# Performance work log

Hardware: AMD Instinct MI355X
Metric: run time of the kernel (lower is better)

## Reference

```python
"""Hybrid decoder trunk (2 layers) with Hymba-style parallel head groups.

Each layer: RMSNorm -> ONE combined input projection whose columns are partitioned
among three causal token mixers running in parallel on the same normalised input:
  A) multi-head latent attention (low-rank compressed q and kv, decoupled rotary key),
  B) differential attention (two softmax maps per head, difference weights the values,
     learned lambda, per-head RMSNorm scaled by (1 - lambda_init)),
  C) sliding-window (128) grouped-query attention with learned per-head sinks, in banded
     128-position blocks.
Head-group outputs are concatenated and passed through ONE output projection, added to the
residual; then RMSNorm -> dense SwiGLU FFN -> residual. A single T5 relative-position bias
table (32 causal log buckets x heads of B and C) is shared by both layers. 16 learned meta
tokens are prepended (positions 0..15) in a leading 128-slot block (slots 16..127 are
masked padding), so real tokens start exactly on a block boundary; they are dropped at the end.

Inputs: x (BATCH, SEQ, D_MODEL) float32 plus parameters (see setup_inputs).
Output: (BATCH, SEQ, D_MODEL).
"""
import math
import jax, jax.numpy as jnp
from jax import lax

D_MODEL = 1024
BATCH = 4
SEQ = 8192
DEPTH = 2

N_META = 16
BLK = 128
META_BLK = BLK

MLA_HEADS = 6
MLA_Q_RANK = 256
MLA_KV_RANK = 128
MLA_NOPE = 64
MLA_ROPE = 32
MLA_V = 64
ROPE_THETA = 10000.0

DIFF_HEADS = 4
DIFF_QK = 32
DIFF_V = 2 * DIFF_QK

SWA_HEADS = 6
SWA_KV_HEADS = 2
SWA_HD = 64
WINDOW = 128

REL_BUCKETS = 32
REL_MAX_DIST = 128
N_BIAS_HEADS = DIFF_HEADS + SWA_HEADS

D_FF = -(-(8 * D_MODEL) // (3 * 256)) * 256
NEG_INF = -1e30

IN_WIDTHS = (MLA_Q_RANK, MLA_KV_RANK, MLA_ROPE,
             DIFF_HEADS * 2 * DIFF_QK, DIFF_HEADS * 2 * DIFF_QK, DIFF_HEADS * DIFF_V,
             SWA_HEADS * SWA_HD, SWA_KV_HEADS * SWA_HD, SWA_KV_HEADS * SWA_HD)
D_IN = sum(IN_WIDTHS)
IN_OFFSETS = tuple(sum(IN_WIDTHS[:i + 1]) for i in range(len(IN_WIDTHS) - 1))
D_MIX = MLA_HEADS * MLA_V + DIFF_HEADS * DIFF_V + SWA_HEADS * SWA_HD


def rms_norm(x, g, eps=1e-6):
    xf = x.astype(jnp.float32)
    y = xf * lax.rsqrt(jnp.mean(xf * xf, axis=-1, keepdims=True) + eps)
    return (y * g.astype(jnp.float32)).astype(x.dtype)


def rotate(x, cos, sin):
    x1, x2 = jnp.split(x, 2, axis=-1)
    return jnp.concatenate([x1 * cos - x2 * sin, x2 * cos + x1 * sin], axis=-1)


def t5_bucket(q_pos, k_pos):
    """Causal T5 bucket of distance n = q_pos - k_pos >= 0."""
    n = jnp.maximum(q_pos - k_pos, 0)
    max_exact = REL_BUCKETS // 2
    nf = jnp.maximum(n, max_exact).astype(jnp.float32)
    large = max_exact + (jnp.log(nf / max_exact) / math.log(REL_MAX_DIST / max_exact)
                         * (REL_BUCKETS - max_exact)).astype(jnp.int32)
    large = jnp.minimum(large, REL_BUCKETS - 1)
    return jnp.where(n < max_exact, n, large)


def masked_softmax(logits, mask):
    z = jnp.where(mask, logits.astype(jnp.float32), NEG_INF)
    return jax.nn.softmax(z, axis=-1)


def mla_mixer(c_q, c_kv, k_rope, q_norm, w_qb, kv_norm, w_kvb, cos, sin, idx, valid):
    B, L, _ = c_q.shape
    q = (rms_norm(c_q, q_norm) @ w_qb).reshape(B, L, MLA_HEADS, MLA_NOPE + MLA_ROPE)
    q_nope = q[..., :MLA_NOPE]
    q_rot = rotate(q[..., MLA_NOPE:], cos[None, :, None], sin[None, :, None])
    kv = (rms_norm(c_kv, kv_norm) @ w_kvb).reshape(B, L, MLA_HEADS, MLA_NOPE + MLA_V)
    k_nope, v = kv[..., :MLA_NOPE], kv[..., MLA_NOPE:]
    k_rot = rotate(k_rope, cos[None], sin[None])
    scale = (MLA_NOPE + MLA_ROPE) ** -0.5

    def one_block(i):
        s = i * BLK
        qn = lax.dynamic_slice_in_dim(q_nope, s, BLK, axis=1)
        qr = lax.dynamic_slice_in_dim(q_rot, s, BLK, axis=1)
        logits = (jnp.einsum('bqhd,bkhd->bhqk', qn, k_nope)
                  + jnp.einsum('bqhd,bkd->bhqk', qr, k_rot)) * scale
        q_idx = s + jnp.arange(BLK)
        mask = (idx[None, :] <= q_idx[:, None]) & valid[None, :]
        p = masked_softmax(logits, mask).astype(v.dtype)
        return jnp.einsum('bhqk,bkhd->bqhd', p, v)

    out = lax.map(one_block, jnp.arange(L // BLK))
    return out.transpose(1, 0, 2, 3, 4).reshape(B, L, MLA_HEADS * MLA_V)


def diff_mixer(q, k, v, lam_p, sub_g, lam_init, bias_tab, pos, idx, valid):
    B, L, _ = q.shape
    q = q.reshape(B, L, DIFF_HEADS, 2, DIFF_QK)
    k = k.reshape(B, L, DIFF_HEADS, 2, DIFF_QK)
    v = v.reshape(B, L, DIFF_HEADS, DIFF_V)
    lp = lam_p.astype(jnp.float32)
    lam = jnp.exp(jnp.sum(lp[0] * lp[1])) - jnp.exp(jnp.sum(lp[2] * lp[3])) + lam_init
    scale = DIFF_QK ** -0.5

    def one_block(i):
        s = i * BLK
        qb = lax.dynamic_slice_in_dim(q, s, BLK, axis=1)
        q_idx = s + jnp.arange(BLK)
        q_pos = lax.dynamic_slice_in_dim(pos, s, BLK)
        bias = bias_tab[t5_bucket(q_pos[:, None], pos[None, :])]
        bias = bias.transpose(2, 0, 1).astype(jnp.float32)
        logits = jnp.einsum('bqhcd,bkhcd->bchqk', qb, k).astype(jnp.float32) * scale + bias[None, None]
        mask = (idx[None, :] <= q_idx[:, None]) & valid[None, :]
        p = masked_softmax(logits, mask)
        attn = (p[:, 0] - lam * p[:, 1]).astype(v.dtype)
        return jnp.einsum('bhqk,bkhd->bqhd', attn, v)

    out = lax.map(one_block, jnp.arange(L // BLK))
    out = out.transpose(1, 0, 2, 3, 4).reshape(B, L, DIFF_HEADS, DIFF_V)
    out = rms_norm(out, sub_g) * (1.0 - lam_init)
    return out.reshape(B, L, DIFF_HEADS * DIFF_V)


def swa_mixer(q, k, v, sinks, bias_tab, pos, real):
    B, L, _ = q.shape
    nb = L // BLK
    G, R = SWA_KV_HEADS, SWA_HEADS // SWA_KV_HEADS
    qb = q.reshape(B, nb, BLK, G, R, SWA_HD)
    kb = k.reshape(B, nb, BLK, G, SWA_HD)
    vb = v.reshape(B, nb, BLK, G, SWA_HD)

    def band(t, meta):
        prev = jnp.concatenate([t[:, :1], t[:, :-1]], axis=1)
        meta_b = jnp.broadcast_to(meta[:, None], (B, nb) + meta.shape[1:])
        return jnp.concatenate([meta_b, prev, t], axis=2)

    keys = band(kb, k.reshape(B, L, G, SWA_HD)[:, :N_META])
    vals = band(vb, v.reshape(B, L, G, SWA_HD)[:, :N_META])
    K = N_META + 2 * BLK
    blk = jnp.arange(nb)
    ar = jnp.arange(BLK)
    q_idx = blk[:, None] * BLK + ar[None, :]
    prev_idx = jnp.maximum(blk - 1, 0)[:, None] * BLK + ar[None, :]
    k_idx = jnp.concatenate([jnp.broadcast_to(jnp.arange(N_META), (nb, N_META)), prev_idx, q_idx], axis=1)
    in_band = jnp.arange(K) >= N_META
    q_pos, k_pos = pos[q_idx], pos[k_idx]
    causal = k_idx[:, None, :] <= q_idx[:, :, None]
    window_ok = (q_pos[:, :, None] - k_pos[:, None, :]) < WINDOW
    mask = causal & jnp.where(in_band[None, None, :], real[k_idx][:, None, :] & window_ok, True)
    bias = bias_tab[t5_bucket(q_pos[:, :, None], k_pos[:, None, :])]
    bias = bias.transpose(0, 3, 1, 2).reshape(nb, G, R, BLK, K).astype(jnp.float32)
    logits = jnp.einsum('bnqgrd,bnkgd->bngrqk', qb, keys).astype(jnp.float32) * (SWA_HD ** -0.5) + bias[None]
    logits = jnp.where(mask[None, :, None, None], logits, NEG_INF)
    sink = sinks.astype(jnp.float32).reshape(G, R)[None, None, :, :, None, None]
    m = jnp.maximum(jnp.max(logits, axis=-1, keepdims=True), sink)
    p = jnp.exp(logits - m)
    p = p / (jnp.sum(p, axis=-1, keepdims=True) + jnp.exp(sink - m))
    out = jnp.einsum('bngrqk,bnkgd->bnqgrd', p.astype(v.dtype), vals)
    return out.reshape(B, L, SWA_HEADS * SWA_HD)


def setup_inputs(seed: int = 0) -> dict:
    key = jax.random.key(seed)
    ks = jax.random.split(key, 20)
    n = jax.random.normal
    f32 = jnp.float32
    return {
        "x": n(ks[0], (BATCH, SEQ, D_MODEL), f32),
        "meta_tokens": n(ks[1], (N_META, D_MODEL), f32),
        "rel_bias": 0.5 * n(ks[2], (REL_BUCKETS, N_BIAS_HEADS), f32),
        "attn_norm": 1.0 + 0.02 * n(ks[3], (DEPTH, D_MODEL), f32),
        "w_in": n(ks[4], (DEPTH, D_MODEL, D_IN), f32) * D_MODEL ** -0.5,
        "mla_q_norm": 1.0 + 0.02 * n(ks[5], (DEPTH, MLA_Q_RANK), f32),
        "mla_w_qb": n(ks[6], (DEPTH, MLA_Q_RANK, MLA_HEADS * (MLA_NOPE + MLA_ROPE)), f32) * MLA_Q_RANK ** -0.5,
        "mla_kv_norm": 1.0 + 0.02 * n(ks[7], (DEPTH, MLA_KV_RANK), f32),
        "mla_w_kvb": n(ks[8], (DEPTH, MLA_KV_RANK, MLA_HEADS * (MLA_NOPE + MLA_V)), f32) * MLA_KV_RANK ** -0.5,
        "diff_lambda": 0.1 * n(ks[9], (DEPTH, 4, DIFF_QK), f32),
        "diff_subln": 1.0 + 0.02 * n(ks[10], (DEPTH, DIFF_V), f32),
        "swa_sinks": n(ks[11], (DEPTH, SWA_HEADS), f32),
        "w_out": n(ks[12], (DEPTH, D_MIX, D_MODEL), f32) * D_MIX ** -0.5,
        "ffn_norm": 1.0 + 0.02 * n(ks[13], (DEPTH, D_MODEL), f32),
        "w_gate": n(ks[14], (DEPTH, D_MODEL, D_FF), f32) * D_MODEL ** -0.5,
        "w_up": n(ks[15], (DEPTH, D_MODEL, D_FF), f32) * D_MODEL ** -0.5,
        "w_down": n(ks[16], (DEPTH, D_FF, D_MODEL), f32) * D_FF ** -0.5,
        "final_norm": 1.0 + 0.02 * n(ks[17], (D_MODEL,), f32),
    }


def reference(x, meta_tokens, rel_bias, attn_norm, w_in, mla_q_norm, mla_w_qb, mla_kv_norm, mla_w_kvb,
              diff_lambda, diff_subln, swa_sinks, w_out, ffn_norm, w_gate, w_up, w_down, final_norm):
    B = x.shape[0]
    meta = jnp.broadcast_to(meta_tokens.astype(x.dtype)[None], (B, N_META, D_MODEL))
    pad = jnp.zeros((B, META_BLK - N_META, D_MODEL), x.dtype)
    h = jnp.concatenate([meta, pad, x], axis=1)
    L = h.shape[1]
    idx = jnp.arange(L)
    real = idx >= META_BLK
    valid = real | (idx < N_META)
    pos = jnp.where(real, idx - META_BLK + N_META, jnp.minimum(idx, N_META - 1))
    inv_freq = ROPE_THETA ** (-jnp.arange(0, MLA_ROPE, 2, dtype=jnp.float32) / MLA_ROPE)
    ang = pos.astype(jnp.float32)[:, None] * inv_freq[None, :]
    cos, sin = jnp.cos(ang).astype(x.dtype), jnp.sin(ang).astype(x.dtype)
    bias_b, bias_c = rel_bias[:, :DIFF_HEADS], rel_bias[:, DIFF_HEADS:]

    for l in range(DEPTH):
        hn = rms_norm(h, attn_norm[l])
        proj = hn @ w_in[l]
        c_q, c_kv, k_rope, dq, dk, dv, sq, sk, sv = jnp.split(proj, IN_OFFSETS, axis=-1)
        y_a = mla_mixer(c_q, c_kv, k_rope, mla_q_norm[l], mla_w_qb[l], mla_kv_norm[l], mla_w_kvb[l],
                        cos, sin, idx, valid)
        lam_init = 0.8 - 0.6 * math.exp(-0.3 * l)
        y_b = diff_mixer(dq, dk, dv, diff_lambda[l], diff_subln[l], lam_init, bias_b, pos, idx, valid)
        y_c = swa_mixer(sq, sk, sv, swa_sinks[l], bias_c, pos, real)
        h = h + jnp.concatenate([y_a, y_b, y_c], axis=-1) @ w_out[l]
        hn = rms_norm(h, ffn_norm[l])
        h = h + (jax.nn.silu(hn @ w_gate[l]) * (hn @ w_up[l])) @ w_down[l]

    h = rms_norm(h, final_norm)
    return h[:, META_BLK:]
```

## Files before the change

kernel.hip:

```cpp
#include <hip/hip_runtime.h>
#include <hip/hip_cooperative_groups.h>
#include <cstdio>
#include <cstdint>
namespace cg = cooperative_groups;

typedef unsigned short bf16_t;
typedef short bf16x8 __attribute__((ext_vector_type(8)));
typedef float f32x4 __attribute__((ext_vector_type(4)));
typedef float f32x16 __attribute__((ext_vector_type(16)));
typedef unsigned u32x2 __attribute__((ext_vector_type(2)));
typedef unsigned u32x4 __attribute__((ext_vector_type(4)));
#define LAS __attribute__((address_space(3)))
typedef LAS unsigned char* ldsp_t;

constexpr int DM = 1024, SEQ = 8192, E = 8256  , NREAL = 32768, ROWS = 33024  ;
constexpr int DFF = 2816, N_IN = 2048, N_GU = 5632;
constexpr float LOG2E = 1.4426950408889634f;
constexpr float QSC_A = 0.10206207261596575f * LOG2E;
constexpr float QSC_D = 0.17677669529663687f * LOG2E;
constexpr float QSC_S = 0.125f * LOG2E;
constexpr float NEG = -1e30f;

constexpr size_t WS_CTL = 0;
constexpr size_t WS_ROPE = 4096;
// ... 12 lines not shown
constexpr size_t WS_KA = WS_QA + 4ull * 6 * E * 96 * 2;
constexpr size_t WS_VTA = WS_KA + 4ull * 6 * E * 96 * 2;
constexpr size_t WS_QD = WS_VTA + 4ull * 6 * 64 * E * 2;
constexpr size_t WS_KD = WS_QD + 4ull * 4 * E * 64 * 2;
constexpr size_t WS_VTD = WS_KD + 4ull * 4 * E * 64 * 2;
constexpr size_t WS_QS = WS_VTD + 4ull * 4 * 64 * E * 2;
constexpr size_t WS_KS = WS_QS + 4ull * 6 * E * 64 * 2;
constexpr size_t WS_VTS = WS_KS + 4ull * 2 * E * 64 * 2;
constexpr size_t WS_ATT_END = WS_VTS + 4ull * 2 * 64 * E * 2;
constexpr size_t WS_ACT = WS_ATT;
constexpr size_t WS_ACT_END = WS_ACT + (size_t)ROWS * DFF * 2;
constexpr size_t WS_END = WS_ATT_END > WS_ACT_END ? WS_ATT_END : WS_ACT_END;
static_assert(WS_END <= 512ull * 1024 * 1024, "workspace too large");
static_assert(WS_WIN % 256 == 0 && WS_H % 256 == 0 && WS_ATT % 256 == 0, "alignment");

constexpr int LDS_BYTES = 131072 + 2048;
constexpr int RS_OFF = 131072;
constexpr int SLOT_OFF = 131072 + 1024;

#ifndef EN
#define EN 0xFFFF
#endif
extern __shared__ __attribute__((aligned(16))) unsigned char lds_raw[];

struct Params {
  const float *x, *meta, *rel_bias, *attn_norm, *w_in, *q_norm, *w_qb, *kv_norm, *w_kvb, *dlam, *subln, *sinks, *w_out, *ffn_norm,
      *w_gate, *w_up, *w_down, *final_norm;
  float* out; unsigned char* ws;
};

__device__ const unsigned char T5B[129] = {0, 1, 2, 3, 4, 5, 6, 7, 8, 9, 10, 11, 12, 13, 14, 15, 16, 16, 16, 17, 17, 18, 18, 18, 19, 19, 19, 20, 20, 20, 20, 21, 21, 21, 21, 22, 22, 22, 22, 22, 23, 23, 23, 23, 23, 23, 24, 24, 24, 24, 24, 24, 25, 25, 25, 25, 25, 25, 25, 26, 26, 26, 26, 26, 26, 26, 26, 27, 27, 27, 27, 27, 27, 27, 27, 27, 27, 28, 28, 28, 28, 28, 28, 28, 28, 28, 28, 29, 29, 29, 29, 29, 29, 29, 29, 29, 29, 29, 29, 30, 30, 30, 30, 30, 30, 30, 30, 30, 30, 30, 30, 30, 30, 31, 31, 31, 31, 31, 31, 31, 31, 31, 31, 31, 31, 31, 31, 31, 31};
__device__ const float INVF[16] = {0x1.0000000000000p+0f, 0x1.1feb340000000p-1f, 0x1.43d1360000000p-2f, 0x1.6c310e0000000p-3f, 0x1.99999a0000000p-4f, 0x1.ccab860000000p-5f, 0x1.030dc40000000p-5f, 0x1.235a720000000p-6f, 0x1.47ae140000000p-7f, 0x1.7089380000000p-8f, 0x1.9e7c6e0000000p-9f, 0x1.d22a500000000p-10f, 0x1.0624de0000000p-10f, 0x1.26d42c0000000p-11f, 0x1.4b96be0000000p-12f, 0x1.74eea60000000p-13f};

__device__ __forceinline__ unsigned cvt_pk_bf16(float lo, float hi) { unsigned r; asm("v_cvt_pk_bf16_f32 %0, %1, %2" : "=v"(r) : "v"(lo), "v"(hi)); return r; }
__device__ __forceinline__ int launder(int x) { asm volatile("" : "+v"(x)); return x; }
__device__ __forceinline__ int ltid() { return launder((int)threadIdx.x); }
__device__ __forceinline__ float bf2f(unsigned short b) { return __uint_as_float(((unsigned)b) << 16); }
__device__ __forceinline__ unsigned short f2bf(float f) { return (unsigned short)(cvt_pk_bf16(f, f) & 0xffffu); }
__device__ __forceinline__ void store4bf(bf16_t* p, f32x4 v) { u32x2 w; w.x = cvt_pk_bf16(v[0], v[1]); w.y = cvt_pk_bf16(v[2], v[3]); *(u32x2*)p = w; }
__device__ __forceinline__ bool row_be(int r, int& b, int& e) {
  if (r < NREAL) { b = r >> 13; e = 64 + (r & 8191); return true; }
  const int m = r - NREAL; b = (m >> 4) & 3; e = m & 15; return m < 64;
}
__device__ __forceinline__ int pos_of_e(int e) { return e >= 64 ? e - 48 : e; }
__device__ __forceinline__ float wave_sum(float v) {
  v += __shfl_xor(v, 32); v += __shfl_xor(v, 16); v += __shfl_xor(v, 8); v += __shfl_xor(v, 4); v += __shfl_xor(v, 2); v += __shfl_xor(v, 1); return v;
}

constexpr int BM = 256, BK = 64, HALF = 128, HTB = HALF * BK * 2, NXCD = 8, WGM = 8;
__device__ __forceinline__ int lds_byte(int r, int c) { const int st = (r >> 4) * 2 + (c >> 5), rr = r & 15, cc = c & 31, ob = rr * 64 + cc * 2; return st * 1024 + (ob ^ (((ob >> 9) & 1) << 5)); }
__device__ __forceinline__ void stage_rc(int b, int& R, int& C) { const int st = b / 1024, sb = b % 1024, swz = sb ^ (((sb >> 9) & 1) << 5); R = (st >> 1) * 16 + swz / 64; C = (st & 1) * 32 + (swz % 64) / 2; }

__device__ __forceinline__ bool tile_order(int nM, int nN, long L, int& pm, int& pn) {
  const int nwg = nM * nN; if (L >= nwg) return false;
  int wgid = (int)L; { const int q = nwg / NXCD, r = nwg % NXCD, xcd = wgid % NXCD, off = wgid / NXCD; wgid = (xcd < r ? xcd * (q + 1) : r * (q + 1) + (xcd - r) * q) + off; }
  const int nig = WGM * nN, gid = wgid / nig, fm = gid * WGM, gsz = (nM - fm) < WGM ? (nM - fm) : WGM;
  pm = fm + ((wgid % nig) % gsz); pn = (wgid % nig) / gsz; return true;
}

#define G_SA(b, h) (lds_raw + ((b) * 2 + (h)) * HTB)
#define G_SB(b, h) (lds_raw + (4 + (b) * 2 + (h)) * HTB)
#define G_STAGE(P, BASE, LD, br, kt) do { const char* _gp = (const char*)((BASE) + (size_t)(br) * (LD) + (size_t)(kt) * BK); \
    _Pragma("unroll") for (int _i = 0; _i < 2; ++_i) \
      __builtin_amdgcn_global_load_lds((const unsigned*)(_gp + off_##BASE[_i]), (unsigned*)((P) + tid * 16 + _i * 8192), 16, 0, 0); } while (0)
#define G_LDA(dst, b, h) _Pragma("unroll") for (int m = 0; m < 4; ++m) _Pragma("unroll") for (int k = 0; k < 2; ++k) \
    dst[m][k] = *reinterpret_cast<const bf16x8*>(G_SA(b, h) + lds_byte(wr * 64 + m * 16 + fr, k * 32 + fq * 8))
#define G_LDB(dst, b, h) _Pragma("unroll") for (int n = 0; n < 2; ++n) _Pragma("unroll") for (int k = 0; k < 2; ++k) \
// ... 195 lines not shown
  for (int i = 0; i < 4; ++i) gv[i] = *(const f32x4*)(g + lane * 4 + 256 * i);
  for (int row = gw; row < ROWS; row += nw) {
    const float* p = row < NREAL ? x + (size_t)row * DM : meta + (size_t)((row - NREAL) & 15) * DM; const bool live = row < NREAL + 64;
    p += lane * 4; f32x4 v[4]; float ss = 0.f;
#pragma unroll
    for (int i = 0; i < 4; ++i) { v[i] = live ? *(const f32x4*)(p + 256 * i) : (f32x4){0.f, 0.f, 0.f, 0.f}; ss += v[i][0] * v[i][0] + v[i][1] * v[i][1] + v[i][2] * v[i][2] + v[i][3] * v[i][3]; }
    ss = wave_sum(ss); const float rs = rsqrtf(ss * (1.0f / 1024.0f) + 1e-6f);
    float* hq = H + (size_t)row * DM + lane * 4; bf16_t* q = HN + (size_t)row * DM + lane * 4;
#pragma unroll
    for (int i = 0; i < 4; ++i) { *(f32x4*)(hq + 256 * i) = v[i]; store4bf(q + 256 * i, v[i] * rs * gv[i]); }
  }
}
__device__ __forceinline__ void final_phase(const float* H, const float* g, float* out) {
  const int lane = ltid() & 63, gw = blockIdx.x * 8 + (ltid() >> 6), nw = gridDim.x * 8;
  f32x4 gv[4];
#pragma unroll
  for (int i = 0; i < 4; ++i) gv[i] = *(const f32x4*)(g + lane * 4 + 256 * i);
  for (int row = gw; row < NREAL; row += nw) {
    const float* p = H + (size_t)row * DM + lane * 4; f32x4 v[4]; float ss = 0.f;
#pragma unroll
    for (int i = 0; i < 4; ++i) { v[i] = *(const f32x4*)(p + 256 * i); ss += v[i][0] * v[i][0] + v[i][1] * v[i][1] + v[i][2] * v[i][2] + v[i][3] * v[i][3]; }
    ss = wave_sum(ss); const float rs = rsqrtf(ss * (1.0f / 1024.0f) + 1e-6f);
    float* q = out + (size_t)row * DM + lane * 4;
#pragma unroll
    for (int i = 0; i < 4; ++i) *(f32x4*)(q + 256 * i) = v[i] * rs * gv[i];
  }
}

__device__ __forceinline__ int rowmap(int id, int n) { return id == 0 ? n : id == 1 ? (n < 416 ? n : n + 96) : id == 2 ? ((n >> 7) * 256 + (n & 127)) : ((n >> 7) * 256 + 128 + (n & 127)); }
__device__ __forceinline__ void wt_job(const float* __restrict__ W, int K, int N, bf16_t* __restrict__ Wt, int ldo, int mapid, const float* __restrict__ gain, int rot) {
  LAS float* tile = (LAS float*)lds_raw;
  const int tid = ltid(), ntk = K / 64, ntn = N / 32, tot = ntk * ntn;
  const int vb = (blockIdx.x + rot) % gridDim.x;
  for (int t = vb; t < tot; t += gridDim.x) {
    const int k0 = (t % ntk) * 64, n0 = (t / ntk) * 32;
    { const int n = tid & 31, kk = tid >> 5;
#pragma unroll
      for (int i = 0; i < 4; ++i) { const int k = kk + 16 * i; float v = W[(size_t)(k0 + k) * N + n0 + n]; if (gain) v *= gain[k0 + k]; tile[n * 65 + k] = v; } }
    __syncthreads();
    if (tid < 256) { const int n = tid >> 3, kc = tid & 7; LAS const float* s = tile + n * 65 + kc * 8; u32x4 w;
      w.x = cvt_pk_bf16(s[0], s[1]); w.y = cvt_pk_bf16(s[2], s[3]); w.z = cvt_pk_bf16(s[4], s[5]); w.w = cvt_pk_bf16(s[6], s[7]);
      *(u32x4*)(Wt + (size_t)rowmap(mapid, n0 + n) * ldo + k0 + kc * 8) = w; }
    __syncthreads();
  }
}
__device__ __forceinline__ void zero_rows(bf16_t* p, int rows, int rowelems, int ld) {
  const int cpr = rowelems / 8, tot = rows * cpr;
  for (int i = blockIdx.x * 512 + ltid(); i < tot; i += gridDim.x * 512) { const int r = i / cpr, c = i % cpr; *(u32x4*)(p + (size_t)r * ld + c * 8) = (u32x4){0u, 0u, 0u, 0u}; }
}

__device__ __forceinline__ void prologue(const Params& P) {
  unsigned char* ws = P.ws; const int tid = ltid();
  if (blockIdx.x == 0 && tid < 64) {
    unsigned* ctl = (unsigned*)(ws + WS_CTL);
    if (tid < 8) ctl[tid] = 0u;
#pragma unroll
    for (int l = 0; l < 2; ++l) {
      const float* lp = P.dlam + l * 128; float v = tid < 32 ? lp[tid] * lp[32 + tid] : lp[64 + tid - 32] * lp[96 + tid - 32];
      v += __shfl_xor(v, 16); v += __shfl_xor(v, 8); v += __shfl_xor(v, 4); v += __shfl_xor(v, 2); v += __shfl_xor(v, 1);
      const float s01 = __shfl(v, 0), s23 = __shfl(v, 32); const float li = l == 0 ? 0.2f : 0.35550906f;
      if (tid == 0) ((float*)ctl)[8 + l] = __expf(s01) - __expf(s23) + li;
    }
  }
  { float2* rope = (float2*)(ws + WS_ROPE);
    for (int i = blockIdx.x * 512 + tid; i < 8208 * 16; i += gridDim.x * 512) { const float ang = (float)(i >> 4) * INVF[i & 15]; float s, c; sincosf(ang, &s, &c); rope[i] = make_float2(c, s); } }
  for (int l = 0; l < 2; ++l) {
    bf16_t* win = (bf16_t*)(ws + WS_WIN) + (size_t)l * N_IN * 1024; bf16_t* wqb = (bf16_t*)(ws + WS_WQB) + (size_t)l * 768 * 256; bf16_t* wkvb = (bf16_t*)(ws + WS_WKVB) + (size_t)l * 768 * 256;
    wt_job(P.w_in + (size_t)l * 1024 * 1824, 1024, 1824, win, 1024, 1, nullptr, 0);
    wt_job(P.w_gate + (size_t)l * 1024 * DFF, 1024, DFF, (bf16_t*)(ws + WS_WGU) + (size_t)l * N_GU * 1024, 1024, 2, nullptr, 144);
    wt_job(P.w_up + (size_t)l * 1024 * DFF, 1024, DFF, (bf16_t*)(ws + WS_WGU) + (size_t)l * N_GU * 1024, 1024, 3, nullptr, 16);
    wt_job(P.w_down + (size_t)l * DFF * 1024, DFF, 1024, (bf16_t*)(ws + WS_WDN) + (size_t)l * 1024 * DFF, DFF, 0, nullptr, 144);
    wt_job(P.w_out + (size_t)l * 1024 * 1024, 1024, 1024, (bf16_t*)(ws + WS_WOUT) + (size_t)l * 1024 * 1024, 1024, 0, nullptr, 16);
    wt_job(P.w_qb + (size_t)l * 256 * 576, 256, 576, wqb, 256, 0, P.q_norm + l * 256, 16);
    wt_job(P.w_kvb + (size_t)l * 128 * 768, 128, 768, wkvb, 256, 0, P.kv_norm + l * 128, 88);
    zero_rows(win + 416 * 1024, 96, 1024, 1024); zero_rows(win + 1920 * 1024, 128, 1024, 1024);
    zero_rows(wqb + 576 * 256, 192, 256, 256); zero_rows(wkvb + 128, 768, 128, 256);
  }
  zero_rows((bf16_t*)(ws + WS_KA) + 16 * 96, 24, 48 * 96, E * 96); zero_rows((bf16_t*)(ws + WS_VTA) + 16, 24 * 64, 48, E);
  zero_rows((bf16_t*)(ws + WS_KD) + 16 * 64, 16, 48 * 64, E * 64); zero_rows((bf16_t*)(ws + WS_VTD) + 16, 16 * 64, 48, E);
  zero_rows((bf16_t*)(ws + WS_KS) + 16 * 64, 8, 48 * 64, E * 64); zero_rows((bf16_t*)(ws + WS_VTS) + 16, 8 * 64, 48, E);
  init_phase(P.x, P.meta, P.attn_norm, (float*)(ws + WS_H), (bf16_t*)(ws + WS_HN));
}

struct SM { float m, l; f32x16 o0, o1; };

__device__ __forceinline__ float max3f(float a, float b, float c) { float r; asm("v_max3_f32 %0, %1, %2, %3" : "=v"(r) : "v"(a), "v"(b), "v"(c)); return r; }

__device__ __forceinline__ void softmax_core(f32x16& s0, f32x16& s1, SM& st, ldsp_t vb, int hh, int r) {
  float zmax = max3f(s0[0], s0[1], s0[2]);
#pragma unroll
  for (int k = 0; k < 6; ++k) zmax = max3f(zmax, s0[3 + 2 * k], s0[4 + 2 * k]);
  zmax = max3f(zmax, s0[15], s1[0]);
#pragma unroll
  for (int k = 0; k < 7; ++k) zmax = max3f(zmax, s1[1 + 2 * k], s1[2 + 2 * k]);
  zmax = fmaxf(zmax, s1[15]);
  zmax = fmaxf(zmax, __shfl_xor(zmax, 32));
  const float mn = fmaxf(st.m, zmax), alpha = __builtin_amdgcn_exp2f(st.m - mn); st.m = mn;
  float ls = 0.f;
#pragma unroll
  for (int i = 0; i < 16; ++i) { s0[i] = __builtin_amdgcn_exp2f(s0[i] - mn); s1[i] = __builtin_amdgcn_exp2f(s1[i] - mn); ls += s0[i] + s1[i]; }
  st.l = st.l * alpha + ls;
#pragma unroll
  for (int i = 0; i < 16; ++i) { st.o0[i] *= alpha; st.o1[i] *= alpha; }
  bf16x8 pf[2][2];
#pragma unroll
  for (int s2 = 0; s2 < 2; ++s2) {
    u32x4 w0, w1;
    w0.x = cvt_pk_bf16(s0[8 * s2 + 0], s0[8 * s2 + 1]); w0.y = cvt_pk_bf16(s0[8 * s2 + 2], s0[8 * s2 + 3]); w0.z = cvt_pk_bf16(s0[8 * s2 + 4], s0[8 * s2 + 5]); w0.w = cvt_pk_bf16(s0[8 * s2 + 6], s0[8 * s2 + 7]);
    w1.x = cvt_pk_bf16(s1[8 * s2 + 0], s1[8 * s2 + 1]); w1.y = cvt_pk_bf16(s1[8 * s2 + 2], s1[8 * s2 + 3]); w1.z = cvt_pk_bf16(s1[8 * s2 + 4], s1[8 * s2 + 5]); w1.w = cvt_pk_bf16(s1[8 * s2 + 6], s1[8 * s2 + 7]);
    pf[0][s2] = __builtin_bit_cast(bf16x8, w0); pf[1][s2] = __builtin_bit_cast(bf16x8, w1);
  }
#pragma unroll
  for (int kb = 0; kb < 2; ++kb)
#pragma unroll
    for (int s2 = 0; s2 < 2; ++s2) {
      const bf16x8 a0 = *(LAS const bf16x8*)(vb + r * 144 + (kb * 32 + s2 * 16 + hh * 8) * 2);
      const bf16x8 a1 = *(LAS const bf16x8*)(vb + (32 + r) * 144 + (kb * 32 + s2 * 16 + hh * 8) * 2);
      st.o0 = __builtin_amdgcn_mfma_f32_32x32x16_bf16(a0, pf[kb][s2], st.o0, 0, 0, 0);
      st.o1 = __builtin_amdgcn_mfma_f32_32x32x16_bf16(a1, pf[kb][s2], st.o1, 0, 0, 0);
    }
  __builtin_amdgcn_sched_group_barrier(0x100, 4, 1);
  __builtin_amdgcn_sched_group_barrier(0x8, 2, 1); __builtin_amdgcn_sched_group_barrier(0x100, 2, 1);
  __builtin_amdgcn_sched_group_barrier(0x8, 2, 1); __builtin_amdgcn_sched_group_barrier(0x100, 2, 1);
  __builtin_amdgcn_sched_group_barrier(0x8, 4, 1);
}

template <int MODE, bool lookup, int MK>
__device__ __forceinline__ void softmax_pv(f32x16& s0, f32x16& s1, SM& st, ldsp_t vb, LAS const float* tab, int t, int e_q, int posq, int hh, int r, bool mask_rt) {
  const bool need_mask = MK == 1 || (MK == 2 && mask_rt);
  const int ekb = 64 * t + 8 * hh, koff = t == 0 ? 0 : 48, klim = t == 0 ? 16 : 0x7fffffff;
  if (MODE != 0) {
    if (lookup) {
#pragma unroll
      for (int i = 0; i < 16; ++i) { const int ek = ekb + (i & 7) + 16 * (i >> 3); int n0 = posq - (ek - koff), n1 = n0 - 32; n0 = min(max(n0, 0), 128); n1 = min(max(n1, 0), 128); s0[i] += tab[n0]; s1[i] += tab[n1]; }
    }
  }
  if (need_mask) {
#pragma unroll
    for (int i = 0; i < 16; ++i) { const int ek0 = ekb + (i & 7) + 16 * (i >> 3), ek1 = ek0 + 32;
      const bool v0 = (ek0 <= e_q) && (ek0 < klim) && (MODE != 2 || t == 0 || (e_q - ek0 < 128));
      const bool v1 = (ek1 <= e_q) && (ek1 < klim) && (MODE != 2 || t == 0 || (e_q - ek1 < 128));
      s0[i] = v0 ? s0[i] : NEG; s1[i] = v1 ? s1[i] : NEG; }
  }
  softmax_core(s0, s1, st, vb, hh, r);
}

template <int MODE>
__device__ __forceinline__ void attn_item(const Params& P, int layer, int b, int h, int map, int qb) {
  constexpr int DK = MODE == 0 ? 96 : (MODE == 1 ? 32 : 64), KLD = MODE == 0 ? 96 : 64, NST = DK / 16, KSTR = DK * 2 + 16, CPR = DK / 8, KBUF = 64 * KSTR, VBUF = 64 * 144;
  constexpr int NKC = 64 * CPR, NLK = (NKC + 511) / 512;
  unsigned char* ws = P.ws;
  const int tid = ltid(), w = tid >> 6, lane = tid & 63, r = lane & 31, hh = lane >> 5;
  const ldsp_t lds = (ldsp_t)lds_raw;
  LAS float* tab = (LAS float*)(lds + 2 * KBUF + 2 * VBUF);
  const bf16_t *qp, *kp, *vp; int bcol = 0;
  if (MODE == 0) { qp = (const bf16_t*)(ws + WS_QA) + (size_t)(b * 6 + h) * E * 96; kp = (const bf16_t*)(ws + WS_KA) + (size_t)(b * 6 + h) * E * 96; vp = (const bf16_t*)(ws + WS_VTA) + (size_t)(b * 6 + h) * 64 * E; }
  else if (MODE == 1) { qp = (const bf16_t*)(ws + WS_QD) + (size_t)(b * 4 + h) * E * 64 + map * 32; kp = (const bf16_t*)(ws + WS_KD) + (size_t)(b * 4 + h) * E * 64 + map * 32; vp = (const bf16_t*)(ws + WS_VTD) + (size_t)(b * 4 + h) * 64 * E; bcol = h; }
  else { const int g = h / 3; qp = (const bf16_t*)(ws + WS_QS) + (size_t)(b * 6 + h) * E * 64; kp = (const bf16_t*)(ws + WS_KS) + (size_t)(b * 2 + g) * E * 64; vp = (const bf16_t*)(ws + WS_VTS) + (size_t)(b * 2 + g) * 64 * E; bcol = 4 + h; }
  const bool meta = qb < 0;
  const int eq0 = meta ? 0 : 64 + 256 * qb + 32 * w, e_q = eq0 + r;
  const bool active = !meta || w == 0, qvalid = !meta || (w == 0 && r < 16);
  const int posq = pos_of_e(e_q);
  if (MODE != 0) { if (tid < 129) tab[tid] = P.rel_bias[T5B[tid] * 10 + bcol] * LOG2E; }
  bf16x8 qf[NST];
#pragma unroll
  for (int s = 0; s < NST; ++s) qf[s] = qvalid ? *(const bf16x8*)(qp + (size_t)e_q * KLD + s * 16 + hh * 8) : (bf16x8){0, 0, 0, 0, 0, 0, 0, 0};
  int tstart = 1, ntl;
  if (meta) ntl = 1; else if (MODE == 2) { tstart = max(1, 4 * qb - 1); ntl = 4 * qb + 6 - tstart; } else ntl = 4 * qb + 5;
  SM sa;
  sa.m = NEG; sa.l = 0.f;
#pragma unroll
  for (int i = 0; i < 16; ++i) { sa.o0[i] = 0.f; sa.o1[i] = 0.f; }
  if (MODE == 2) { sa.m = P.sinks[layer * 6 + h] * LOG2E; sa.l = hh == 0 ? 1.f : 0.f; }
  float cfar = 0.f; if (MODE == 1) cfar = P.rel_bias[31 * 10 + bcol] * LOG2E;
  u32x4 stK[NLK], stV;
  auto issueK = [&](int t) {
#pragma unroll
    for (int u = 0; u < NLK; ++u) { const int c = tid + 512 * u; if (c < NKC) { const int row = c / CPR, cc = c % CPR; stK[u] = *(const u32x4*)(kp + (size_t)(64 * t + row) * KLD + cc * 8); } }
  };
  auto issueV = [&](int t) { const int row = tid >> 3, cc = tid & 7; stV = *(const u32x4*)(vp + (size_t)row * E + 64 * t + cc * 8); };
  auto commitK = [&](int bufi) {
#pragma unroll
    for (int u = 0; u < NLK; ++u) { const int c = tid + 512 * u; if (c < NKC) { const int row = c / CPR, cc = c % CPR; *(LAS u32x4*)(lds + bufi * KBUF + row * KSTR + cc * 16) = stK[u]; } }
  };
  auto commitV = [&](int bufi) { const int row = tid >> 3, cc = tid & 7; *(LAS u32x4*)(lds + 2 * KBUF + bufi * VBUF + row * 144 + cc * 16) = stV; };
  auto tile_of = [&](int i) { return i == 0 ? 0 : tstart + i - 1; };
  auto skipf = [&](int t) { bool sk = !active; if (t > 0) { if (64 * t > eq0 + 31) sk = true; if (MODE == 2 && eq0 - (64 * t + 63) >= 128) sk = true; } return sk; };
  const int pr = (r & 0x13) | ((r & 4) << 1) | ((r & 8) >> 1);
  auto lookf = [&](int t) { return MODE != 0 && (t == 0 || MODE == 2 || (eq0 - (64 * t + 63) < 128)); };
  auto qk = [&](f32x16& s0, f32x16& s1, int bufi, int t) {
    const ldsp_t kbuf = lds + bufi * KBUF;
    const float init = (MODE == 1 && !lookf(t)) ? cfar : 0.f;
#pragma unroll
    for (int q = 0; q < 16; ++q) { s0[q] = init; s1[q] = init; }
#pragma unroll
    for (int s = 0; s < NST; ++s) {
      const bf16x8 a0 = *(LAS const bf16x8*)(kbuf + pr * KSTR + s * 32 + hh * 16);
      const bf16x8 a1 = *(LAS const bf16x8*)(kbuf + (32 + pr) * KSTR + s * 32 + hh * 16);
      s0 = __builtin_amdgcn_mfma_f32_32x32x16_bf16(a0, qf[s], s0, 0, 0, 0);
      s1 = __builtin_amdgcn_mfma_f32_32x32x16_bf16(a1, qf[s], s1, 0, 0, 0);
    }
    __builtin_amdgcn_sched_group_barrier(0x100, 4, 0);
#pragma unroll
    for (int s = 0; s < NST - 2; ++s) { __builtin_amdgcn_sched_group_barrier(0x8, 2, 0); __builtin_amdgcn_sched_group_barrier(0x100, 2, 0); }
    __builtin_amdgcn_sched_group_barrier(0x8, 4, 0);
  };
  issueK(0); issueV(0); commitK(0); commitV(0);
  if (ntl > 1) { issueK(tile_of(1)); commitK(1); }
  __syncthreads();
  f32x16 sA0, sA1, sB0, sB1;
  if (!skipf(0)) qk(sA0, sA1, 0, 0);
  __syncthreads();
#define ATT_STEP(i, C0, C1, N0, N1) { \
    const int t = tile_of(i); const bool has1 = (i) + 1 < ntl, has2 = (i) + 2 < ntl; const int tn = has1 ? tile_of((i) + 1) : 0; \
    if (has2) issueK(tile_of((i) + 2)); if (has1) issueV(tn); \
    const bool sk = skipf(t), skn = !has1 || skipf(tn); \
    const bool need_mask = t == 0 || (64 * t + 63 > eq0) || (MODE == 2 && (eq0 + 31 - 64 * t >= 128)); \
    const bool lookup = lookf(t); \
    const ldsp_t vbuf = lds + 2 * KBUF + ((i) & 1) * VBUF; \
    if (!skn) qk(N0, N1, ((i) + 1) & 1, tn); \
    if (!sk) { \
      if (MODE == 0) softmax_pv<MODE, false, 2>(C0, C1, sa, vbuf, tab, t, e_q, posq, hh, r, need_mask); \
      else if (MODE == 2) softmax_pv<MODE, true, 2>(C0, C1, sa, vbuf, tab, t, e_q, posq, hh, r, need_mask); \
      else if (need_mask) softmax_pv<MODE, true, 1>(C0, C1, sa, vbuf, tab, t, e_q, posq, hh, r, true); \
      else if (lookup) softmax_pv<MODE, true, 0>(C0, C1, sa, vbuf, tab, t, e_q, posq, hh, r, false); \
      else softmax_pv<MODE, false, 0>(C0, C1, sa, vbuf, tab, t, e_q, posq, hh, r, false); } \
    if (has2) commitK((i) & 1); if (has1) commitV(((i) + 1) & 1); \
    __syncthreads(); }
  for (int i = 0; i < ntl; i += 2) {
    ATT_STEP(i, sA0, sA1, sB0, sB1)
    if (i + 1 < ntl) ATT_STEP(i + 1, sB0, sB1, sA0, sA1)
  }
#undef ATT_STEP
  const float la = sa.l + __shfl_xor(sa.l, 32), ia = 1.0f / la;
  if (qvalid) {
    const int row = meta ? NREAL + 16 * b + e_q : b * SEQ + (e_q - 64);
    if (MODE == 1) {
      float* yp = (float*)(ws + WS_DTMP) + ((size_t)map * ROWS + row) * 256 + h * 64 + 4 * hh;
#pragma unroll
      for (int g = 0; g < 4; ++g) {
        *(f32x4*)(yp + 8 * g) = (f32x4){sa.o0[4 * g] * ia, sa.o0[4 * g + 1] * ia, sa.o0[4 * g + 2] * ia, sa.o0[4 * g + 3] * ia};
        *(f32x4*)(yp + 32 + 8 * g) = (f32x4){sa.o1[4 * g] * ia, sa.o1[4 * g + 1] * ia, sa.o1[4 * g + 2] * ia, sa.o1[4 * g + 3] * ia};
      }
    } else {
      const int ycol = MODE == 0 ? h * 64 : 640 + h * 64;
      bf16_t* yp = (bf16_t*)(ws + WS_HN) + (size_t)row * DM + ycol + 4 * hh;
#pragma unroll
      for (int g = 0; g < 4; ++g) {
        store4bf(yp + 8 * g, (f32x4){sa.o0[4 * g] * ia, sa.o0[4 * g + 1] * ia, sa.o0[4 * g + 2] * ia, sa.o0[4 * g + 3] * ia});
        store4bf(yp + 32 + 8 * g, (f32x4){sa.o1[4 * g] * ia, sa.o1[4 * g + 1] * ia, sa.o1[4 * g + 2] * ia, sa.o1[4 * g + 3] * ia});
      }
    }
  }
}

constexpr int N_BIG = 32 * 56, N_SWA = 32 * 24, N_META = 80, N_ITEMS = N_BIG + N_SWA + N_META;
__device__ __forceinline__ void attn_phase(const Params& P, int layer) {
  unsigned* ctr = (unsigned*)(P.ws + WS_CTL) + layer;
  LAS volatile int* slot = (LAS volatile int*)(lds_raw + SLOT_OFF);
  for (;;) {
    __syncthreads();
    if (ltid() == 0) *slot = (int)atomicAdd(ctr, 1u);
    __syncthreads();
    const int idx = *slot;
    if (idx >= N_ITEMS) break;
    if (idx < N_BIG) { const int qb = 31 - idx / 56, j = idx % 56;
      if (j < 32) { if (EN & 16) attn_item<1>(P, layer, j >> 3, (j >> 1) & 3, j & 1, qb); } else { if (EN & 8) attn_item<0>(P, layer, (j - 32) / 6, (j - 32) % 6, 0, qb); } }
    else if (idx < N_BIG + N_SWA) { const int j = idx - N_BIG, qb = j / 24, rem = j % 24; if (EN & 32) attn_item<2>(P, layer, rem / 6, rem % 6, 0, qb); }
    else { const int j = idx - N_BIG - N_SWA;
      if (j < 24) { if (EN & 8) attn_item<0>(P, layer, j / 6, j % 6, 0, -1); } else if (j < 56) { const int k = j - 24; if (EN & 16) attn_item<1>(P, layer, k >> 3, (k >> 1) & 3, k & 1, -1); } else { const int k = j - 56; if (EN & 32) attn_item<2>(P, layer, k / 6, k % 6, 0, -1); } }
  }
}

__device__ __forceinline__ void diff_combine(const Params& P, int layer) {
  const int lane = ltid() & 63, gw = blockIdx.x * 8 + (ltid() >> 6), nw = gridDim.x * 8;
  const float lam = ((const float*)(P.ws + WS_CTL))[8 + layer], li = layer == 0 ? 0.2f : 0.35550906f;
  const f32x4 g = *(const f32x4*)(P.subln + layer * 64 + (lane & 15) * 4);
  const float* d0 = (const float*)(P.ws + WS_DTMP); const float* d1 = d0 + (size_t)ROWS * 256;
  for (int row = gw; row < NREAL + 64; row += nw) {
    const f32x4 a = *(const f32x4*)(d0 + (size_t)row * 256 + lane * 4), b = *(const f32x4*)(d1 + (size_t)row * 256 + lane * 4);
    f32x4 y = a - b * lam;
    float ss = y[0] * y[0] + y[1] * y[1] + y[2] * y[2] + y[3] * y[3];
    ss += __shfl_xor(ss, 8); ss += __shfl_xor(ss, 4); ss += __shfl_xor(ss, 2); ss += __shfl_xor(ss, 1);
    const float rs = rsqrtf(ss * (1.0f / 64.0f) + 1e-6f) * (1.0f - li);
    store4bf((bf16_t*)(P.ws + WS_HN) + (size_t)row * DM + 384 + lane * 4, y * rs * g);
  }
}

__global__ void __launch_bounds__(512) mega(Params P) {
  cg::grid_group grid = cg::this_grid();
  unsigned char* ws = P.ws;
  if (EN & 1) prologue(P);
  grid.sync();
  float* H = (float*)(ws + WS_H); bf16_t* HN = (bf16_t*)(ws + WS_HN); bf16_t* CQKV = (bf16_t*)(ws + WS_CQKV);
  const float2* rope = (const float2*)(ws + WS_ROPE);
  for (int l = 0; l < 2; ++l) {
    if (l > 0) { norm_phase(H, P.attn_norm + l * DM, HN); grid.sync(); }
// ... 44 lines not shown
```

Measured before the change: 4.850 ms.

## Add lazy softmax rescaling, simplify attention pipeline, vectorize weight transpose

The online softmax now subtracts the running max inside the QK init and skips the rescale of the accumulators when no lane's tile max exceeds the stored max by more than a threshold. The aim is to cut exp and multiply work per tile. The attention loop drops the software-pipelined QK of the next tile and the double register sets, keeping a single tile in flight with K and V issued together. Weight transposition now loads float4 and handles four tiles per pass. Several helpers swap inline asm for builtins and readfirstlane to reduce VGPR use. Deferring the rescale risks larger exponent ranges, and removing the QK/softmax overlap may lose latency hiding.

```diff
diff --git a/kernel.hip b/kernel.hip
--- a/kernel.hip
+++ b/kernel.hip
@@ -68,7 +68,9 @@
 __device__ const unsigned char T5B[129] = {0, 1, 2, 3, 4, 5, 6, 7, 8, 9, 10, 11, 12, 13, 14, 15, 16, 16, 16, 17, 17, 18, 18, 18, 19, 19, 19, 20, 20, 20, 20, 21, 21, 21, 21, 22, 22, 22, 22, 22, 23, 23, 23, 23, 23, 23, 24, 24, 24, 24, 24, 24, 25, 25, 25, 25, 25, 25, 25, 26, 26, 26, 26, 26, 26, 26, 26, 27, 27, 27, 27, 27, 27, 27, 27, 27, 27, 28, 28, 28, 28, 28, 28, 28, 28, 28, 28, 29, 29, 29, 29, 29, 29, 29, 29, 29, 29, 29, 29, 30, 30, 30, 30, 30, 30, 30, 30, 30, 30, 30, 30, 30, 30, 31, 31, 31, 31, 31, 31, 31, 31, 31, 31, 31, 31, 31, 31, 31, 31};
 __device__ const float INVF[16] = {0x1.0000000000000p+0f, 0x1.1feb340000000p-1f, 0x1.43d1360000000p-2f, 0x1.6c310e0000000p-3f, 0x1.99999a0000000p-4f, 0x1.ccab860000000p-5f, 0x1.030dc40000000p-5f, 0x1.235a720000000p-6f, 0x1.47ae140000000p-7f, 0x1.7089380000000p-8f, 0x1.9e7c6e0000000p-9f, 0x1.d22a500000000p-10f, 0x1.0624de0000000p-10f, 0x1.26d42c0000000p-11f, 0x1.4b96be0000000p-12f, 0x1.74eea60000000p-13f};
 
-__device__ __forceinline__ unsigned cvt_pk_bf16(float lo, float hi) { unsigned r; asm("v_cvt_pk_bf16_f32 %0, %1, %2" : "=v"(r) : "v"(lo), "v"(hi)); return r; }
+typedef __bf16 bf16v2 __attribute__((ext_vector_type(2)));
+typedef float f32x2 __attribute__((ext_vector_type(2)));
+__device__ __forceinline__ unsigned cvt_pk_bf16(float lo, float hi) { const f32x2 v = {lo, hi}; return __builtin_bit_cast(unsigned, __builtin_convertvector(v, bf16v2)); }
 __device__ __forceinline__ int launder(int x) { asm volatile("" : "+v"(x)); return x; }
 __device__ __forceinline__ int ltid() { return launder((int)threadIdx.x); }
 __device__ __forceinline__ float bf2f(unsigned short b) { return __uint_as_float(((unsigned)b) << 16); }
@@ -330,15 +332,22 @@
   LAS float* tile = (LAS float*)lds_raw;
   const int tid = ltid(), ntk = K / 64, ntn = N / 32, tot = ntk * ntn;
   const int vb = (blockIdx.x + rot) % gridDim.x;
-  for (int t = vb; t < tot; t += gridDim.x) {
-    const int k0 = (t % ntk) * 64, n0 = (t / ntk) * 32;
-    { const int n = tid & 31, kk = tid >> 5;
-#pragma unroll
-      for (int i = 0; i < 4; ++i) { const int k = kk + 16 * i; float v = W[(size_t)(k0 + k) * N + n0 + n]; if (gain) v *= gain[k0 + k]; tile[n * 65 + k] = v; } }
+  const int n4 = tid & 7, k = tid >> 3;
+  for (int t0 = vb * 4; t0 < tot; t0 += gridDim.x * 4) {
+    f32x4 v[4];
+#pragma unroll
+    for (int j = 0; j < 4; ++j) { const int t = t0 + j; if (t < tot) { const int k0 = (t % ntk) * 64, n0 = (t / ntk) * 32;
+        v[j] = *(const f32x4*)(W + (size_t)(k0 + k) * N + n0 + n4 * 4); if (gain) v[j] *= gain[k0 + k]; } }
+#pragma unroll
+    for (int j = 0; j < 4; ++j) if (t0 + j < tot) {
+#pragma unroll
+      for (int q = 0; q < 4; ++q) tile[j * 2080 + (n4 * 4 + q) * 65 + k] = v[j][q]; }
     __syncthreads();
-    if (tid < 256) { const int n = tid >> 3, kc = tid & 7; LAS const float* s = tile + n * 65 + kc * 8; u32x4 w;
-      w.x = cvt_pk_bf16(s[0], s[1]); w.y = cvt_pk_bf16(s[2], s[3]); w.z = cvt_pk_bf16(s[4], s[5]); w.w = cvt_pk_bf16(s[6], s[7]);
-      *(u32x4*)(Wt + (size_t)rowmap(mapid, n0 + n) * ldo + k0 + kc * 8) = w; }
+#pragma unroll
+    for (int h2 = 0; h2 < 2; ++h2) { const int j = (tid >> 8) + 2 * h2, t = t0 + j;
+      if (t < tot) { const int k0 = (t % ntk) * 64, n0 = (t / ntk) * 32, n = (tid & 255) >> 3, kc = tid & 7; LAS const float* s = tile + j * 2080 + n * 65 + kc * 8; u32x4 w;
+        w.x = cvt_pk_bf16(s[0], s[1]); w.y = cvt_pk_bf16(s[2], s[3]); w.z = cvt_pk_bf16(s[4], s[5]); w.w = cvt_pk_bf16(s[6], s[7]);
+        *(u32x4*)(Wt + (size_t)rowmap(mapid, n0 + n) * ldo + k0 + kc * 8) = w; } }
     __syncthreads();
   }
 }
@@ -382,24 +391,24 @@
 
 struct SM { float m, l; f32x16 o0, o1; };
 
-__device__ __forceinline__ float max3f(float a, float b, float c) { float r; asm("v_max3_f32 %0, %1, %2, %3" : "=v"(r) : "v"(a), "v"(b), "v"(c)); return r; }
-
-__device__ __forceinline__ void softmax_core(f32x16& s0, f32x16& s1, SM& st, ldsp_t vb, int hh, int r) {
-  float zmax = max3f(s0[0], s0[1], s0[2]);
-#pragma unroll
-  for (int k = 0; k < 6; ++k) zmax = max3f(zmax, s0[3 + 2 * k], s0[4 + 2 * k]);
-  zmax = max3f(zmax, s0[15], s1[0]);
-#pragma unroll
-  for (int k = 0; k < 7; ++k) zmax = max3f(zmax, s1[1 + 2 * k], s1[2 + 2 * k]);
-  zmax = fmaxf(zmax, s1[15]);
-  zmax = fmaxf(zmax, __shfl_xor(zmax, 32));
-  const float mn = fmaxf(st.m, zmax), alpha = __builtin_amdgcn_exp2f(st.m - mn); st.m = mn;
+__device__ __forceinline__ float max3f(float a, float b, float c) { return __builtin_fmaxf(__builtin_fmaxf(a, b), c); }
+
+constexpr float DEFER_THR = 8.0f;
+template <bool SLOW>
+__device__ __forceinline__ void softmax_core(f32x16& s0, f32x16& s1, SM& st, float zt, float boff, bool need, ldsp_t vb, int hh, int r) {
   float ls = 0.f;
-#pragma unroll
-  for (int i = 0; i < 16; ++i) { s0[i] = __builtin_amdgcn_exp2f(s0[i] - mn); s1[i] = __builtin_amdgcn_exp2f(s1[i] - mn); ls += s0[i] + s1[i]; }
-  st.l = st.l * alpha + ls;
-#pragma unroll
-  for (int i = 0; i < 16; ++i) { st.o0[i] *= alpha; st.o1[i] *= alpha; }
+  if (SLOW) {
+    const float mn = need ? zt : st.m, alpha = __builtin_amdgcn_exp2f(st.m - mn), dd = mn - boff; st.m = mn;
+#pragma unroll
+    for (int i = 0; i < 16; ++i) { s0[i] = __builtin_amdgcn_exp2f(s0[i] - dd); s1[i] = __builtin_amdgcn_exp2f(s1[i] - dd); ls += s0[i] + s1[i]; }
+    st.l = st.l * alpha + ls;
+#pragma unroll
+    for (int i = 0; i < 16; ++i) { st.o0[i] *= alpha; st.o1[i] *= alpha; }
+  } else {
+#pragma unroll
+    for (int i = 0; i < 16; ++i) { s0[i] = __builtin_amdgcn_exp2f(s0[i]); s1[i] = __builtin_amdgcn_exp2f(s1[i]); ls += s0[i] + s1[i]; }
+    st.l += ls;
+  }
   bf16x8 pf[2][2];
 #pragma unroll
   for (int s2 = 0; s2 < 2; ++s2) {
@@ -422,9 +431,22 @@
   __builtin_amdgcn_sched_group_barrier(0x8, 2, 1); __builtin_amdgcn_sched_group_barrier(0x100, 2, 1);
   __builtin_amdgcn_sched_group_barrier(0x8, 4, 1);
 }
+__device__ __forceinline__ void softmax_tile(f32x16& s0, f32x16& s1, SM& st, float boff, ldsp_t vb, int hh, int r) {
+  float zmax = max3f(s0[0], s0[1], s0[2]);
+#pragma unroll
+  for (int k = 0; k < 6; ++k) zmax = max3f(zmax, s0[3 + 2 * k], s0[4 + 2 * k]);
+  zmax = max3f(zmax, s0[15], s1[0]);
+#pragma unroll
+  for (int k = 0; k < 7; ++k) zmax = max3f(zmax, s1[1 + 2 * k], s1[2 + 2 * k]);
+  zmax = fmaxf(zmax, s1[15]);
+  zmax = fmaxf(zmax, __shfl_xor(zmax, 32));
+  const float zt = zmax + boff; const bool need = zt > st.m + DEFER_THR;
+  if (__any(need || (st.m != boff))) softmax_core<true>(s0, s1, st, zt, boff, need, vb, hh, r);
+  else softmax_core<false>(s0, s1, st, zt, boff, need, vb, hh, r);
+}
 
 template <int MODE, bool lookup, int MK>
-__device__ __forceinline__ void softmax_pv(f32x16& s0, f32x16& s1, SM& st, ldsp_t vb, LAS const float* tab, int t, int e_q, int posq, int hh, int r, bool mask_rt) {
+__device__ __forceinline__ void softmax_pv(f32x16& s0, f32x16& s1, SM& st, float boff, ldsp_t vb, LAS const float* tab, int t, int e_q, int posq, int hh, int r, bool mask_rt, float negv) {
   const bool need_mask = MK == 1 || (MK == 2 && mask_rt);
   const int ekb = 64 * t + 8 * hh, koff = t == 0 ? 0 : 48, klim = t == 0 ? 16 : 0x7fffffff;
   if (MODE != 0) {
@@ -438,9 +460,9 @@
     for (int i = 0; i < 16; ++i) { const int ek0 = ekb + (i & 7) + 16 * (i >> 3), ek1 = ek0 + 32;
       const bool v0 = (ek0 <= e_q) && (ek0 < klim) && (MODE != 2 || t == 0 || (e_q - ek0 < 128));
       const bool v1 = (ek1 <= e_q) && (ek1 < klim) && (MODE != 2 || t == 0 || (e_q - ek1 < 128));
-      s0[i] = v0 ? s0[i] : NEG; s1[i] = v1 ? s1[i] : NEG; }
-  }
-  softmax_core(s0, s1, st, vb, hh, r);
+      s0[i] = v0 ? s0[i] : negv; s1[i] = v1 ? s1[i] : negv; }
+  }
+  softmax_tile(s0, s1, st, boff, vb, hh, r);
 }
 
 template <int MODE>
@@ -448,7 +470,7 @@
   constexpr int DK = MODE == 0 ? 96 : (MODE == 1 ? 32 : 64), KLD = MODE == 0 ? 96 : 64, NST = DK / 16, KSTR = DK * 2 + 16, CPR = DK / 8, KBUF = 64 * KSTR, VBUF = 64 * 144;
   constexpr int NKC = 64 * CPR, NLK = (NKC + 511) / 512;
   unsigned char* ws = P.ws;
-  const int tid = ltid(), w = tid >> 6, lane = tid & 63, r = lane & 31, hh = lane >> 5;
+  const int tid = ltid(), w = __builtin_amdgcn_readfirstlane(tid >> 6), lane = tid & 63, r = lane & 31, hh = lane >> 5;
   const ldsp_t lds = (ldsp_t)lds_raw;
   LAS float* tab = (LAS float*)(lds + 2 * KBUF + 2 * VBUF);
   const bf16_t *qp, *kp, *vp; int bcol = 0;
@@ -486,9 +508,10 @@
   auto skipf = [&](int t) { bool sk = !active; if (t > 0) { if (64 * t > eq0 + 31) sk = true; if (MODE == 2 && eq0 - (64 * t + 63) >= 128) sk = true; } return sk; };
   const int pr = (r & 0x13) | ((r & 4) << 1) | ((r & 8) >> 1);
   auto lookf = [&](int t) { return MODE != 0 && (t == 0 || MODE == 2 || (eq0 - (64 * t + 63) < 128)); };
-  auto qk = [&](f32x16& s0, f32x16& s1, int bufi, int t) {
+  auto qk = [&](f32x16& s0, f32x16& s1, float& boff, int bufi, int t) {
     const ldsp_t kbuf = lds + bufi * KBUF;
-    const float init = (MODE == 1 && !lookf(t)) ? cfar : 0.f;
+    boff = sa.m > -1e29f ? sa.m : 0.f;
+    const float init = ((MODE == 1 && !lookf(t)) ? cfar : 0.f) - boff;
 #pragma unroll
     for (int q = 0; q < 16; ++q) { s0[q] = init; s1[q] = init; }
 #pragma unroll
@@ -504,32 +527,27 @@
     __builtin_amdgcn_sched_group_barrier(0x8, 4, 0);
   };
   issueK(0); issueV(0); commitK(0); commitV(0);
-  if (ntl > 1) { issueK(tile_of(1)); commitK(1); }
   __syncthreads();
-  f32x16 sA0, sA1, sB0, sB1;
-  if (!skipf(0)) qk(sA0, sA1, 0, 0);
-  __syncthreads();
-#define ATT_STEP(i, C0, C1, N0, N1) { \
-    const int t = tile_of(i); const bool has1 = (i) + 1 < ntl, has2 = (i) + 2 < ntl; const int tn = has1 ? tile_of((i) + 1) : 0; \
-    if (has2) issueK(tile_of((i) + 2)); if (has1) issueV(tn); \
-    const bool sk = skipf(t), skn = !has1 || skipf(tn); \
-    const bool need_mask = t == 0 || (64 * t + 63 > eq0) || (MODE == 2 && (eq0 + 31 - 64 * t >= 128)); \
-    const bool lookup = lookf(t); \
-    const ldsp_t vbuf = lds + 2 * KBUF + ((i) & 1) * VBUF; \
-    if (!skn) qk(N0, N1, ((i) + 1) & 1, tn); \
-    if (!sk) { \
-      if (MODE == 0) softmax_pv<MODE, false, 2>(C0, C1, sa, vbuf, tab, t, e_q, posq, hh, r, need_mask); \
-      else if (MODE == 2) softmax_pv<MODE, true, 2>(C0, C1, sa, vbuf, tab, t, e_q, posq, hh, r, need_mask); \
-      else if (need_mask) softmax_pv<MODE, true, 1>(C0, C1, sa, vbuf, tab, t, e_q, posq, hh, r, true); \
-      else if (lookup) softmax_pv<MODE, true, 0>(C0, C1, sa, vbuf, tab, t, e_q, posq, hh, r, false); \
-      else softmax_pv<MODE, false, 0>(C0, C1, sa, vbuf, tab, t, e_q, posq, hh, r, false); } \
-    if (has2) commitK((i) & 1); if (has1) commitV(((i) + 1) & 1); \
-    __syncthreads(); }
-  for (int i = 0; i < ntl; i += 2) {
-    ATT_STEP(i, sA0, sA1, sB0, sB1)
-    if (i + 1 < ntl) ATT_STEP(i + 1, sB0, sB1, sA0, sA1)
-  }
-#undef ATT_STEP
+  f32x16 sA0, sA1; float bA = 0.f;
+  float negv = NEG; asm volatile("" : "+v"(negv));
+  for (int i = 0; i < ntl; ++i) {
+    const int t = tile_of(i); const bool has1 = i + 1 < ntl;
+    if (has1) { const int tn = tile_of(i + 1); issueK(tn); issueV(tn); }
+    const bool sk = skipf(t);
+    const bool need_mask = t == 0 || (64 * t + 63 > eq0) || (MODE == 2 && (eq0 + 31 - 64 * t >= 128));
+    const bool lookup = lookf(t);
+    const ldsp_t vbuf = lds + 2 * KBUF + (i & 1) * VBUF;
+    if (!sk) {
+      qk(sA0, sA1, bA, i & 1, t);
+      if (MODE == 0) softmax_pv<MODE, false, 2>(sA0, sA1, sa, bA, vbuf, tab, t, e_q, posq, hh, r, need_mask, negv);
+      else if (MODE == 2) softmax_pv<MODE, true, 2>(sA0, sA1, sa, bA, vbuf, tab, t, e_q, posq, hh, r, need_mask, negv);
+      else if (need_mask) softmax_pv<MODE, true, 1>(sA0, sA1, sa, bA, vbuf, tab, t, e_q, posq, hh, r, true, negv);
+      else if (lookup) softmax_pv<MODE, true, 0>(sA0, sA1, sa, bA, vbuf, tab, t, e_q, posq, hh, r, false, negv);
+      else softmax_pv<MODE, false, 0>(sA0, sA1, sa, bA, vbuf, tab, t, e_q, posq, hh, r, false, negv);
+    }
+    if (has1) { commitK((i + 1) & 1); commitV((i + 1) & 1); }
+    __syncthreads();
+  }
   const float la = sa.l + __shfl_xor(sa.l, 32), ia = 1.0f / la;
   if (qvalid) {
     const int row = meta ? NREAL + 16 * b + e_q : b * SEQ + (e_q - 64);
@@ -560,7 +578,7 @@
     __syncthreads();
     if (ltid() == 0) *slot = (int)atomicAdd(ctr, 1u);
     __syncthreads();
-    const int idx = *slot;
+    const int idx = __builtin_amdgcn_readfirstlane(*slot);
     if (idx >= N_ITEMS) break;
     if (idx < N_BIG) { const int qb = 31 - idx / 56, j = idx % 56;
       if (j < 32) { if (EN & 16) attn_item<1>(P, layer, j >> 3, (j >> 1) & 3, j & 1, qb); } else { if (EN & 8) attn_item<0>(P, layer, (j - 32) / 6, (j - 32) % 6, 0, qb); } }
```

Measured after the change: 4.771 ms. Within noise of the previous version (-1.6%).
